# Performance work log

Hardware: AMD Instinct MI355X
Metric: run time of the kernel (lower is better)

Reference implementation:

```python
import jax, jax.numpy as jnp
from jax import lax
import numpy as np

D_MODEL = 1024
BATCH = 8
SEQ = 2048
DEPTH = 4
DEC_BATCH = 128
DEC_SEQ = 8
PAST_LEN = 16384

N_MIXERS = 2
EXPAND = 2
D_INNER = EXPAND * D_MODEL
HEAD_DIM = 64
N_HEADS = D_INNER // HEAD_DIM
N_GROUPS = 8
HEADS_PER_GROUP = N_HEADS // N_GROUPS
D_STATE = 128
CONV_WIDTH = 4
CONV_DIM = D_INNER + 2 * N_GROUPS * D_STATE
D_IN_PROJ = 2 * D_INNER + 2 * N_GROUPS * D_STATE + N_HEADS
CHUNK = 128
POOL_WIDTH = EXPAND * D_MODEL
POOL_WINDOWS = (2, 4, 8, 16)
N_POOL_GROUPS = len(POOL_WINDOWS)
POOL_GROUP_DIM = POOL_WIDTH // N_POOL_GROUPS
POOL_STATE = max(POOL_WINDOWS) - 1
N_SSD_LAYERS = (DEPTH + 1) // 2
N_POOL_LAYERS = DEPTH // 2
EPS = 1e-6


def rmsnorm(x, g):
    xf = x.astype(jnp.float32)
    return xf * lax.rsqrt(jnp.mean(xf * xf, axis=-1, keepdims=True) + EPS) * g.astype(jnp.float32)


def ssd_scan(x, dt, A, B, C, h0):
    b, L, H, P = x.shape
    T = min(CHUNK, L)
    nc = L // T
    G, R, N = N_GROUPS, HEADS_PER_GROUP, D_STATE
    x = x.reshape(b, nc, T, G, R, P)
    dt = dt.reshape(b, nc, T, G, R)
    B = B.reshape(b, nc, T, G, N)
    C = C.reshape(b, nc, T, G, N)
    acum = jnp.cumsum(dt * A.reshape(G, R), axis=2)
    seg = acum[:, :, :, None] - acum[:, :, None, :]
    mask = jnp.tril(jnp.ones((T, T), dtype=bool))[:, :, None, None]
    decay = jnp.where(mask, jnp.exp(jnp.where(mask, seg, 0.0)), 0.0)
    CB = jnp.einsum('bctgn,bcsgn->bctsg', C, B)
    xdt = x * dt[..., None]
    y_intra = jnp.einsum('bctsgr,bcsgrp->bctgrp', CB[..., None] * decay, xdt)
    decay_end = jnp.exp(acum[:, :, -1:] - acum)
    chunk_states = jnp.einsum('bctgn,bctgr,bctgrp->bcgrpn', B, decay_end, xdt)
    chunk_decay = jnp.exp(acum[:, :, -1])

    def step(h, inp):
        s, d = inp
        return d[..., None, None] * h + s, h

    h_final, h_prev = lax.scan(step, h0.reshape(b, G, R, P, N),
                               (jnp.moveaxis(chunk_states, 1, 0), jnp.moveaxis(chunk_decay, 1, 0)))
    h_prev = jnp.moveaxis(h_prev, 0, 1)
    y_inter = jnp.einsum('bctgn,bctgr,bcgrpn->bctgrp', C, jnp.exp(acum), h_prev)
    y = (y_intra + y_inter).reshape(b, L, H, P)
    return y, h_final.reshape(b, H, P, N)


def ssd_branch(h, conv_prev, ssm_prev, w_in, conv_w, conv_b, dt_bias, a_log, d_skip, norm_g, w_out):
    b, L, _ = h.shape
    zxbcdt = h @ w_in
    z = zxbcdt[..., :D_INNER]
    xbc = zxbcdt[..., D_INNER:D_INNER + CONV_DIM].astype(jnp.float32)
    dt_raw = zxbcdt[..., D_INNER + CONV_DIM:].astype(jnp.float32)
    xp = jnp.concatenate([conv_prev.astype(jnp.float32), xbc], axis=1)
    conv = conv_b.astype(jnp.float32) + sum(xp[:, k:k + L] * conv_w[k].astype(jnp.float32)
                                            for k in range(CONV_WIDTH))
    new_conv = xp[:, -(CONV_WIDTH - 1):]
    xbc_act = jax.nn.silu(conv)
    xs = xbc_act[..., :D_INNER].reshape(b, L, N_HEADS, HEAD_DIM)
    Bm = xbc_act[..., D_INNER:D_INNER + N_GROUPS * D_STATE].reshape(b, L, N_GROUPS, D_STATE)
    Cm = xbc_act[..., D_INNER + N_GROUPS * D_STATE:].reshape(b, L, N_GROUPS, D_STATE)
    dt = jax.nn.softplus(dt_raw + dt_bias.astype(jnp.float32))
    A = -jnp.exp(a_log.astype(jnp.float32))
    y, new_ssm = ssd_scan(xs, dt, A, Bm, Cm, ssm_prev.astype(jnp.float32))
    y = (y + d_skip.astype(jnp.float32)[:, None] * xs).reshape(b, L, D_INNER)
    gated = (y * jax.nn.silu(z.astype(jnp.float32))).reshape(b, L, N_GROUPS, D_INNER // N_GROUPS)
    gated = gated * lax.rsqrt(jnp.mean(gated * gated, axis=-1, keepdims=True) + EPS)
    gated = gated.reshape(b, L, D_INNER) * norm_g.astype(jnp.float32)
    return gated.astype(h.dtype) @ w_out, new_conv, new_ssm


def pool_branch(h, pool_prev, start_pos, w_in, w_group, ch_scale, w_out):
    b, L, _ = h.shape
    uz = h @ w_in
    u = uz[..., :POOL_WIDTH].astype(jnp.float32)
    z = uz[..., POOL_WIDTH:].astype(jnp.float32)
    up = jnp.concatenate([pool_prev.astype(jnp.float32), u], axis=1)
    cs = jnp.concatenate([jnp.zeros((b, 1, POOL_WIDTH), jnp.float32), jnp.cumsum(up, axis=1)], axis=1)
    off = POOL_STATE + 1
    pos = start_pos + jnp.arange(L)
    groups = []
    for g, w in enumerate(POOL_WINDOWS):
        sl = slice(g * POOL_GROUP_DIM, (g + 1) * POOL_GROUP_DIM)
        win_sum = cs[:, off:off + L, sl] - cs[:, off - w:off - w + L, sl]
        cnt = jnp.minimum(w, pos + 1).astype(jnp.float32)[None, :, None]
        groups.append(win_sum / cnt - u[..., sl])
    pooled = jnp.stack(groups, axis=2)
    mixed = jnp.einsum('blgc,gcd->blgd', pooled, w_group.astype(jnp.float32)).reshape(b, L, POOL_WIDTH)
    mixed = mixed * ch_scale.astype(jnp.float32) * jax.nn.silu(z)
    return mixed.astype(h.dtype) @ w_out, up[:, -POOL_STATE:]


def trunk(x, c, start_pos, ssm_in, conv_in, pool_in, ada_w, ada_b, norm_g,
          ssd_w_in, ssd_conv_w, ssd_conv_b, ssd_dt_bias, ssd_a_log, ssd_d, ssd_norm_g, ssd_w_out,
          pool_w_in, pool_w_group, pool_scale, pool_w_out, final_norm_g):
    new_ssm, new_conv, new_pool = [], [], []
    sc = jax.nn.silu(c.astype(jnp.float32))
    for i in range(DEPTH):
        mod = sc @ ada_w[i].astype(jnp.float32) + ada_b[i].astype(jnp.float32)
        shift, scale, gate = jnp.split(mod, 3, axis=-1)
        hn = (rmsnorm(x, norm_g[i]) * (1.0 + scale[:, None]) + shift[:, None]).astype(x.dtype)
        j = i // N_MIXERS
        if i % N_MIXERS == 0:
            out, cv, st = ssd_branch(hn, conv_in[j], ssm_in[j], ssd_w_in[j], ssd_conv_w[j], ssd_conv_b[j],
                                     ssd_dt_bias[j], ssd_a_log[j], ssd_d[j], ssd_norm_g[j], ssd_w_out[j])
            new_conv.append(cv)
            new_ssm.append(st)
        else:
            out, ps = pool_branch(hn, pool_in[j], start_pos, pool_w_in[j], pool_w_group[j],
                                  pool_scale[j], pool_w_out[j])
            new_pool.append(ps)
        x = (x.astype(jnp.float32) + (1.0 + gate[:, None]) * out.astype(jnp.float32)).astype(x.dtype)
    y = rmsnorm(x, final_norm_g).astype(x.dtype)
    return y, jnp.stack(new_ssm), jnp.stack(new_conv), jnp.stack(new_pool)


def setup_inputs(seed: int = 0) -> dict:
    key = jax.random.key(seed)
    ks = jax.random.split(key, 24)
    nrm = lambda k, shape, s: jax.random.normal(k, shape, jnp.float32) * s
    dt0 = jnp.exp(jax.random.uniform(ks[10], (N_SSD_LAYERS, N_HEADS), jnp.float32,
                                     np.log(1e-3), np.log(1e-1)))
    return {
        "x_prompt": nrm(ks[0], (BATCH, SEQ, D_MODEL), 1.0),
        "x_sample": nrm(ks[1], (DEC_BATCH, DEC_SEQ, D_MODEL), 1.0),
        "state_ssm": nrm(ks[2], (N_SSD_LAYERS, DEC_BATCH, N_HEADS, HEAD_DIM, D_STATE), 0.1),
        "state_conv": nrm(ks[3], (N_SSD_LAYERS, DEC_BATCH, CONV_WIDTH - 1, CONV_DIM), 1.0),
        "state_pool": nrm(ks[4], (N_POOL_LAYERS, DEC_BATCH, POOL_STATE, POOL_WIDTH), 1.0),
        "c_prompt": nrm(ks[5], (BATCH, D_MODEL), 1.0),
        "c_sample": nrm(ks[6], (DEC_BATCH, D_MODEL), 1.0),
        "ada_w": nrm(ks[7], (DEPTH, D_MODEL, 3 * D_MODEL), 0.1 * D_MODEL ** -0.5),
        "ada_b": nrm(ks[8], (DEPTH, 3 * D_MODEL), 0.02),
        "norm_g": 1.0 + nrm(ks[9], (DEPTH, D_MODEL), 0.02),
        "ssd_w_in": nrm(ks[11], (N_SSD_LAYERS, D_MODEL, D_IN_PROJ), D_MODEL ** -0.5),
        "ssd_conv_w": nrm(ks[12], (N_SSD_LAYERS, CONV_WIDTH, CONV_DIM), CONV_WIDTH ** -0.5),
        "ssd_conv_b": nrm(ks[13], (N_SSD_LAYERS, CONV_DIM), 0.02),
        "ssd_dt_bias": dt0 + jnp.log(-jnp.expm1(-dt0)),
        "ssd_a_log": jnp.log(jax.random.uniform(ks[14], (N_SSD_LAYERS, N_HEADS), jnp.float32, 1.0, 16.0)),
        "ssd_d": 1.0 + nrm(ks[15], (N_SSD_LAYERS, N_HEADS), 0.02),
        "ssd_norm_g": 1.0 + nrm(ks[16], (N_SSD_LAYERS, D_INNER), 0.02),
        "ssd_w_out": nrm(ks[17], (N_SSD_LAYERS, D_INNER, D_MODEL), D_INNER ** -0.5),
        "pool_w_in": nrm(ks[18], (N_POOL_LAYERS, D_MODEL, 2 * POOL_WIDTH), D_MODEL ** -0.5),
        "pool_w_group": nrm(ks[19], (N_POOL_LAYERS, N_POOL_GROUPS, POOL_GROUP_DIM, POOL_GROUP_DIM), POOL_GROUP_DIM ** -0.5),
        "pool_scale": 1.0 + nrm(ks[20], (N_POOL_LAYERS, POOL_WIDTH), 0.1),
        "pool_w_out": nrm(ks[21], (N_POOL_LAYERS, POOL_WIDTH, D_MODEL), POOL_WIDTH ** -0.5),
        "final_norm_g": 1.0 + nrm(ks[22], (D_MODEL,), 0.02),
    }


def reference(x_prompt, x_sample, state_ssm, state_conv, state_pool, c_prompt, c_sample,
              ada_w, ada_b, norm_g, ssd_w_in, ssd_conv_w, ssd_conv_b, ssd_dt_bias, ssd_a_log, ssd_d,
              ssd_norm_g, ssd_w_out, pool_w_in, pool_w_group, pool_scale, pool_w_out, final_norm_g):
    weights = (ada_w, ada_b, norm_g, ssd_w_in, ssd_conv_w, ssd_conv_b, ssd_dt_bias, ssd_a_log, ssd_d,
               ssd_norm_g, ssd_w_out, pool_w_in, pool_w_group, pool_scale, pool_w_out, final_norm_g)
    b = x_prompt.shape[0]
    ssm0 = jnp.zeros((N_SSD_LAYERS, b, N_HEADS, HEAD_DIM, D_STATE), jnp.float32)
    conv0 = jnp.zeros((N_SSD_LAYERS, b, CONV_WIDTH - 1, CONV_DIM), jnp.float32)
    pool0 = jnp.zeros((N_POOL_LAYERS, b, POOL_STATE, POOL_WIDTH), jnp.float32)
    y_prompt, ssm_p, conv_p, pool_p = trunk(x_prompt, c_prompt, 0, ssm0, conv0, pool0, *weights)
    y_sample, ssm_s, conv_s, pool_s = trunk(x_sample, c_sample, PAST_LEN, state_ssm, state_conv,
                                            state_pool, *weights)
    return (y_prompt, y_sample, ssm_p, conv_p, pool_p, ssm_s, conv_s, pool_s)
```

## Files before the change

### kernel.hip

```cpp
#include <hip/hip_runtime.h>
#include <hip/hip_cooperative_groups.h>
#include <cstdio>
namespace cg = cooperative_groups;

#ifndef REP_PROMPT
#define REP_PROMPT 1
#endif
#define LAS __attribute__((address_space(3)))
typedef unsigned short bf16_t;
typedef short bf16x8 __attribute__((ext_vector_type(8)));
typedef float f32x4 __attribute__((ext_vector_type(4)));
typedef float f32x16 __attribute__((ext_vector_type(16)));
typedef unsigned u32x4 __attribute__((ext_vector_type(4)));
typedef unsigned u32x2 __attribute__((ext_vector_type(2)));
typedef float f32x2 __attribute__((ext_vector_type(2)));

constexpr int MP = 16384, MT = 17408, DM = 1024;
constexpr int ZXW = 6144;
constexpr size_t O_SSM_P = 17825792, O_CONV_P = 22020096, O_POOL_P = 22216704, O_SSM_S = 22708224, O_CONV_S = 89817088, O_POOL_S = 92962816;

constexpr size_t WS_WT_SSD_IN = 0;
constexpr size_t WS_WT_SSD_OUT = WS_WT_SSD_IN + 2ull * 6400 * 1024 * 2;
constexpr size_t WS_WT_POOL_IN = WS_WT_SSD_OUT + 2ull * 1024 * 2048 * 2;
constexpr size_t WS_WT_POOL_G = WS_WT_POOL_IN + 2ull * 4096 * 1024 * 2;
constexpr size_t WS_WT_POOL_OUT = WS_WT_POOL_G + 2ull * 2048 * 512 * 2;
constexpr size_t WS_WT_ADA = WS_WT_POOL_OUT + 2ull * 1024 * 2048 * 2;
constexpr size_t WS_AC = WS_WT_ADA + 12288ull * 1024 * 2;
constexpr size_t WS_SHIFTA = WS_AC + 256ull * 1024 * 2;
constexpr size_t WS_MOD = WS_SHIFTA + 4ull * 256 * 1024 * 2;
constexpr size_t WS_SB = WS_MOD + 136ull * 12288 * 4;
constexpr size_t WS_APRIME = WS_SB + 4ull * 136 * 6400 * 4;
constexpr size_t WS_SSQ = WS_APRIME + 17408ull * 1024 * 2;
constexpr size_t WS_XW = WS_SSQ + 17408ull * 16 * 4;
constexpr size_t WS_ZX = WS_XW + 17408ull * 1024 * 4;
constexpr size_t WS_DTRAW = WS_ZX + 17408ull * 6144 * 2;
constexpr size_t WS_YG = WS_DTRAW + 17408ull * 32 * 4;
constexpr size_t WS_A2 = WS_YG + 17408ull * 2048 * 2;
constexpr size_t WS_BAR = WS_A2 + 17408ull * 2048 * 2;
constexpr size_t WS_PART = WS_BAR + 16384;
constexpr size_t WS_END = WS_PART + 2ull * 1024 * 1024 * 4;

constexpr int LDS_XB = 149760;
constexpr int LDS_BYTES = 149776;

struct WJob { const float* src; long long doff; int K, N, tiles_n, tile_begin; };
struct WTab { WJob wj[20]; int wtiles; int pad0; };
constexpr int NWJ = 20;
struct Params {
    const float* in[23];
    float* out;
    unsigned char* ws;
};

__device__ __forceinline__ unsigned cvt_pk_bf16(float lo, float hi) { unsigned r; asm("v_cvt_pk_bf16_f32 %0, %1, %2" : "=v"(r) : "v"(lo), "v"(hi)); return r; }
__device__ __forceinline__ float bf_lo(unsigned u) { return __uint_as_float(u << 16); }
__device__ __forceinline__ float bf_hi(unsigned u) { return __uint_as_float(u & 0xffff0000u); }
__device__ __forceinline__ float bf2f(bf16_t b) { return __uint_as_float(((unsigned)b) << 16); }
__device__ __forceinline__ float silu_f(float v) { return v * __builtin_amdgcn_rcpf(1.f + __expf(-v)); }
__device__ __forceinline__ f32x2 silu2(f32x2 v) { const f32x2 e = v * (-1.44269504f); f32x2 d; d.x = __builtin_amdgcn_exp2f(e.x); d.y = __builtin_amdgcn_exp2f(e.y); d = d + 1.f; f32x2 r; r.x = __builtin_amdgcn_rcpf(d.x); r.y = __builtin_amdgcn_rcpf(d.y); return v * r; }
__device__ __forceinline__ float softplus_f(float v) { return v > 20.f ? v : log1pf(__expf(v)); }
__device__ __forceinline__ int otid() { int t = threadIdx.x; asm volatile("" : "+v"(t)); return t; }
__device__ __forceinline__ int row_b(int r) { return r < MP ? (r >> 11) : 8 + ((r - MP) >> 3); }
__device__ __forceinline__ u32x4 pack8(f32x4 a, f32x4 b) { u32x4 r; r.x = cvt_pk_bf16(a.x, a.y); r.y = cvt_pk_bf16(a.z, a.w); r.z = cvt_pk_bf16(b.x, b.y); r.w = cvt_pk_bf16(b.z, b.w); return r; }

namespace pg8 {
constexpr int BM = 256, BK = 64, HALF = 128, HTB = HALF * BK * 2, STAGE_BYTES = 8 * HTB, NXCD = 8, WGM = 8;
__device__ __forceinline__ int lds_byte(int r, int c) { const int st = (r >> 4) * 2 + (c >> 5), rr = r & 15, cc = c & 31, ob = rr * 64 + cc * 2; return st * 1024 + (ob ^ (((ob >> 9) & 1) << 5)); }
__device__ __forceinline__ void stage_rc(int b, int& R, int& C) { const int st = b / 1024, sb = b % 1024, swz = sb ^ (((sb >> 9) & 1) << 5); R = (st >> 1) * 16 + swz / 64; C = (st & 1) * 32 + (swz % 64) / 2; }
__device__ __forceinline__ int perm32(int rho) { const int n = rho >> 4, i = rho & 15; return 8 * (i >> 2) + 4 * n + (i & 3); }

struct Unit { int pm, pn, q; const char* A; const char* B; };

__device__ __forceinline__ void static_unit(int L, int nM, int nN, int& pm, int& pn) {
    const int nwg = nM * nN;
    int wgid = L; { const int q = nwg / NXCD, r = nwg % NXCD, xcd = wgid % NXCD, off = wgid / NXCD; wgid = (xcd < r ? xcd * (q + 1) : r * (q + 1) + (xcd - r) * q) + off; }
    const int nig = WGM * nN, gid = wgid / nig, fm = gid * WGM, gsz = (nM - fm) < WGM ? (nM - fm) : WGM;
    pm = fm + ((wgid % nig) % gsz); pn = (wgid % nig) / gsz;
}
struct MainSched {
    int nM, nN, nwg, G, c, lda, ldb, K, gsh, single;
    const char* A; const char* Bt;
    __device__ void init(int M, int N, int K_, int lda_, int ldb_, const void* A_, const void* Bt_, int gsh_, int single_ = 0) {
        nM = M / BM; nN = N / BM; nwg = nM * nN; G = (int)gridDim.x; c = (int)blockIdx.x; lda = lda_; ldb = ldb_; K = K_; A = (const char*)A_; Bt = (const char*)Bt_; gsh = gsh_; single = single_;
    }
    __device__ bool next(int i, Unit& u) const {
        int koff = 0;
        if (single == 1) { if (i > 0 || c >= 16) return false; u.pm = 64 + (c >> 2); u.pn = c & 3; }
        else if (single == 2) { if (i > 0 || c >= 32) return false; u.pm = 64 + (c >> 3); u.pn = (c >> 1) & 3; koff = (c & 1) * K; }
        else { const long L = (long)i * G + c; if (L >= nwg) return false; static_unit((int)L, nM, nN, u.pm, u.pn); }
        u.q = single == 2 ? (c & 1) : 0;
        u.A = A + ((size_t)u.pm * BM * lda + (size_t)(u.pn >> gsh) * 512 + koff) * 2;
        u.B = Bt + ((size_t)u.pn * BM * ldb + koff) * 2;
        return true;
    }
    __device__ __forceinline__ void a_ready(const Unit&) const {}
};
struct InSched {
    int nN, nP, E, nskip, c, r0, cnt, lda, ldb, K;
    const char* A; const char* Bt; unsigned* tail; unsigned* tmo;
    __device__ void init(int N, const void* A_, const void* Bt_, unsigned* tail_, unsigned* tmo_) {
        nN = N / BM; nP = 64 * nN; c = (int)blockIdx.x; lda = 1024; ldb = 1024; K = 1024; A = (const char*)A_; Bt = (const char*)Bt_; tail = tail_; tmo = tmo_;
        nskip = tail_ != nullptr ? 32 : 0; E = nskip + 4 * nN; r0 = (tail_ != nullptr && c < 16) ? 2 : 0;
        const int tot = (nP - c + 255) / 256; cnt = tot - r0 > 0 ? tot - r0 : 0;
    }
    __device__ bool next(int i, Unit& u) const {
        if (i < cnt) static_unit((i + r0) * 256 + c, 64, nN, u.pm, u.pn);
        else {
            if (c < 16) return false;
            const int e = 255 - c + 240 * (i - cnt); if (e >= E) return false;
            if (e < nskip) static_unit(e < 16 ? e : 256 + (e - 16), 64, nN, u.pm, u.pn);
            else { const int sidx = e - nskip; u.pm = 64 + sidx / nN; u.pn = sidx - (sidx / nN) * nN; }
        }
        u.q = 0;
        u.A = A + (size_t)u.pm * BM * 1024 * 2; u.B = Bt + (size_t)u.pn * BM * 1024 * 2;
        return true;
    }
    __device__ __forceinline__ void a_ready(const Unit& u) const {
        if (tail == nullptr || u.pm < 64) return;
        if (threadIdx.x < 64) {
            unsigned polls = 0;
            while ((unsigned)__builtin_amdgcn_readfirstlane(__hip_atomic_load(tail, __ATOMIC_RELAXED, __HIP_MEMORY_SCOPE_AGENT)) < 16u) {
                __builtin_amdgcn_s_sleep(2);
                if ((++polls & 255u) == 0u) { if (__builtin_amdgcn_readfirstlane(__hip_atomic_load(tmo, __ATOMIC_RELAXED, __HIP_MEMORY_SCOPE_AGENT)) != 0u) break; if (polls > (1u << 22)) { if (threadIdx.x == 0) atomicAdd(tmo, 1u); break; } }
            }
            __builtin_amdgcn_fence(__ATOMIC_ACQUIRE, "agent");
            asm volatile("s_waitcnt vmcnt(0)" ::: "memory");
        }
        asm volatile("" ::: "memory"); __builtin_amdgcn_s_barrier(); asm volatile("" ::: "memory");
    }
};
struct SmallSched {
    int mode, G, c, lda, ldb, K;
    const char* A0; const char* ada; const char* ssd_in; const char* pool_in;
    __device__ bool next(int i, Unit& u) const {
        const long L = (long)i * G + c;
        u.pm = 0;
        if (mode == 0) { if (L >= 48) return false; u.pn = (int)L; u.q = 0; u.A = A0; u.B = ada + (size_t)u.pn * BM * 1024 * 2; return true; }
        if (L >= 82) return false;
        int l = (int)L, q, pn;
        if (l < 25) { q = 0; pn = l; } else if (l < 41) { q = 1; pn = l - 25; } else if (l < 66) { q = 2; pn = l - 41; } else { q = 3; pn = l - 66; }
        u.q = q; u.pn = pn; u.A = A0 + (size_t)q * 256 * 1024 * 2;
        u.B = ((q & 1) ? pool_in + (size_t)(q >> 1) * 4096 * 1024 * 2 : ssd_in + (size_t)(q >> 1) * 6400 * 1024 * 2) + (size_t)pn * BM * 1024 * 2;
        return true;
    }
    __device__ __forceinline__ void a_ready(const Unit&) const {}
};

template <class Epi, class Sched>
__device__ __forceinline__ void gemm_phase(LAS unsigned char* lds, const Sched& S, const Epi& E) {
    const int tid = otid(), wid = __builtin_amdgcn_readfirstlane(tid >> 6), lane = tid & 63, wr = wid >> 2, wc = wid & 3, fr = lane & 15, fq = lane >> 4;
    const int K = S.K, nt = K / BK;
    unsigned voffA[2], voffB[2];
#pragma unroll
    for (int i = 0; i < 2; ++i) { int R, C; stage_rc(tid * 16 + i * 8192, R, C); const int Rb = Epi::PERM ? ((R & ~31) + perm32(R & 31)) : R;
        voffA[i] = (unsigned)(R * S.lda + C) * 2u; voffB[i] = (unsigned)(Rb * S.ldb + C) * 2u; }
    const size_t kstep = (size_t)(BK * 2);
    const size_t hstepA = (size_t)HALF * S.lda * 2, hstepB = (size_t)HALF * S.ldb * 2;
    const unsigned ldsw = (unsigned)wid * 1024u;
    const int aoff = lds_byte(wr * 64 + fr, fq * 8), boff = lds_byte(wc * 32 + fr, fq * 8);
#define PG8_SA(b, h) (((b) * 2 + (h)) * HTB)
#define PG8_SB(b, h) ((4 + (b) * 2 + (h)) * HTB)
#define PG8_STAGE(bufoff, gbase, voff) do { _Pragma("unroll") for (int _i = 0; _i < 2; ++_i) \
        __builtin_amdgcn_global_load_lds((const unsigned*)((const char*)(gbase) + (voff)[_i]), (LAS unsigned*)(lds + (bufoff) + ldsw + _i * 8192), 16, 0, 0); } while (0)
#define PG8_LDA(dst, b, h) do { _Pragma("unroll") for (int m = 0; m < 4; ++m) _Pragma("unroll") for (int k = 0; k < 2; ++k) dst[m][k] = *(const LAS bf16x8*)(lds + PG8_SA(b, h) + aoff + m * 2048 + k * 1024); } while (0)
#define PG8_LDB(dst, b, h) do { _Pragma("unroll") for (int n = 0; n < 2; ++n) _Pragma("unroll") for (int k = 0; k < 2; ++k) dst[n][k] = *(const LAS bf16x8*)(lds + PG8_SB(b, h) + boff + n * 2048 + k * 1024); } while (0)
#define PG8_MMA(ai, bj, At, Bt) do { __builtin_amdgcn_s_setprio(1); _Pragma("unroll") for (int m = 0; m < 4; ++m) _Pragma("unroll") for (int n = 0; n < 2; ++n) _Pragma("unroll") for (int k = 0; k < 2; ++k) \
        acc[ai][bj][m][n] = __builtin_amdgcn_mfma_f32_16x16x32_bf16(Bt[n][k], At[m][k], acc[ai][bj][m][n], 0, 0, 0); __builtin_amdgcn_s_setprio(0); } while (0)
#define PG8_WAIT_V(n) asm volatile("s_waitcnt vmcnt(" #n ")" ::: "memory")
#define PG8_WAIT_L(n) asm volatile("s_waitcnt lgkmcnt(" #n ")" ::: "memory")
#define PG8_BAR __builtin_amdgcn_s_barrier()
#define PG8_SCHED __builtin_amdgcn_sched_barrier(0)
    Unit cur, nxt; int ui = 0;
    if (!S.next(0, cur)) return;
    f32x4 acc[2][2][4][2];
#pragma unroll
    for (int a = 0; a < 2; ++a)
#pragma unroll
        for (int b = 0; b < 2; ++b)
#pragma unroll
            for (int m = 0; m < 4; ++m)
#pragma unroll
                for (int n = 0; n < 2; ++n) acc[a][b][m][n] = (f32x4){0.f, 0.f, 0.f, 0.f};
    bf16x8 At[4][2], B0[2][2], B1[2][2];
    const char* cA = cur.A; const char* cB = cur.B;
    S.a_ready(cur);
    PG8_STAGE(PG8_SB(0, 0), cB, voffB); PG8_STAGE(PG8_SA(0, 0), cA, voffA); PG8_STAGE(PG8_SB(0, 1), cB + hstepB, voffB); PG8_STAGE(PG8_SA(0, 1), cA + hstepA, voffA);
    if (wr == 1) PG8_BAR;
    PG8_WAIT_V(4); PG8_BAR;
    PG8_STAGE(PG8_SB(1, 0), cB + kstep, voffB); PG8_STAGE(PG8_SA(1, 0), cA + kstep, voffA); PG8_STAGE(PG8_SB(1, 1), cB + hstepB + kstep, voffB);
    PG8_WAIT_V(6); PG8_BAR;
    for (;;) {
        const bool has_next = S.next(ui + 1, nxt);
        const char* nA = has_next ? nxt.A : cA; const char* nB = has_next ? nxt.B : cB;
// ... 309 lines not shown
                u32x2 o; o.x = cvt_pk_bf16(a.x, a.y); o.y = cvt_pk_bf16(a.z, a.w);
                *(u32x2*)(ap + (size_t)r * DM + c) = o;
                u32x2 ox; ox.x = cvt_pk_bf16(xv.x, xv.y); ox.y = cvt_pk_bf16(xv.z, xv.w);
                *(u32x2*)(xwb + (size_t)r * DM + c) = ox;
            }
#pragma unroll
            for (int o = 1; o < 64; o <<= 1) ss += __shfl_xor(ss, o);
            if (lane == 0) ssq[r] = ss;
        }
    }
}

__device__ void phase_final(const Params& p, int r_begin, int r_end, int blk0, bool fold) {
    if ((int)blockIdx.x < blk0) return;
    const int tid_ = otid(), lane = tid_ & 63, wv = ((int)blockIdx.x - blk0) * 8 + (tid_ >> 6), nw = ((int)gridDim.x - blk0) * 8;
    const bf16_t* xw = (const bf16_t*)(p.ws + WS_XW);
    const float* ssq = (const float*)(p.ws + WS_SSQ) + 4 * 17408;
    const float* fg = p.in[22];
    for (int r0 = r_begin + wv * 2; r0 < r_end; r0 += nw * 2) {
        f32x4 x[2][4];
#pragma unroll
        for (int h = 0; h < 2; ++h)
#pragma unroll
            for (int q = 0; q < 4; ++q) { const u32x2 v = *(const u32x2*)(xw + (size_t)(r0 + h) * DM + q * 256 + lane * 4); x[h][q] = (f32x4){bf_lo(v.x), bf_hi(v.x), bf_lo(v.y), bf_hi(v.y)}; }
#pragma unroll
        for (int h = 0; h < 2; ++h) {
            const int r = r0 + h;
            float sq = ssq[r];
            if (fold) {
                const float* p0 = (const float*)(p.ws + WS_PART) + (size_t)(r - MP) * 1024, *p1 = p0 + (size_t)1024 * 1024;
                const float* gt = (const float*)(p.ws + WS_MOD) + (size_t)row_b(r) * 12288 + 3 * 3072 + 2048;
                sq = 0.f;
#pragma unroll
                for (int q = 0; q < 4; ++q) {
                    const int c = q * 256 + lane * 4;
                    const f32x4 a = *(const f32x4*)(p0 + c) + *(const f32x4*)(p1 + c), gg = *(const f32x4*)(gt + c) + 1.f;
                    x[h][q] = x[h][q] + gg * a;
                    sq += (x[h][q].x * x[h][q].x + x[h][q].y * x[h][q].y) + (x[h][q].z * x[h][q].z + x[h][q].w * x[h][q].w);
                }
#pragma unroll
                for (int o = 1; o < 64; o <<= 1) sq += __shfl_xor(sq, o);
            }
            const float rstd = rsqrtf(sq * (1.f / 1024.f) + 1e-6f);
#pragma unroll
            for (int q = 0; q < 4; ++q) {
                const int c = q * 256 + lane * 4;
                const f32x4 g = *(const f32x4*)(fg + c);
                *(f32x4*)(p.out + (size_t)r * DM + c) = x[h][q] * rstd * g;
            }
        }
    }
}

__device__ void phase_ssdnorm(const Params& p, int j) {
    const int tid_ = otid(), lane = tid_ & 63, wv = blockIdx.x * 8 + (tid_ >> 6), nw = gridDim.x * 8;
    const bf16_t* yg = (const bf16_t*)(p.ws + WS_YG);
    bf16_t* a2 = (bf16_t*)(p.ws + WS_A2);
    const float* ng = p.in[16] + (size_t)j * 2048;
    for (int r0 = wv * 2; r0 < MT; r0 += nw * 2) {
        u32x4 vv[2][4];
#pragma unroll
        for (int h = 0; h < 2; ++h)
#pragma unroll
            for (int q = 0; q < 4; ++q) vv[h][q] = *(const u32x4*)(yg + (size_t)(r0 + h) * 2048 + q * 512 + lane * 8);
#pragma unroll
        for (int h = 0; h < 2; ++h)
#pragma unroll
            for (int q = 0; q < 4; ++q) {
                const int c = q * 512 + lane * 8;
                const u32x4 v = vv[h][q];
                f32x4 a, b;
                a.x = bf_lo(v.x); a.y = bf_hi(v.x); a.z = bf_lo(v.y); a.w = bf_hi(v.y); b.x = bf_lo(v.z); b.y = bf_hi(v.z); b.z = bf_lo(v.w); b.w = bf_hi(v.w);
                float ss = (a.x * a.x + a.y * a.y) + (a.z * a.z + a.w * a.w) + (b.x * b.x + b.y * b.y) + (b.z * b.z + b.w * b.w);
#pragma unroll
                for (int o = 1; o < 32; o <<= 1) ss += __shfl_xor(ss, o);
                const float rstd = rsqrtf(ss * (1.f / 256.f) + 1e-6f);
                const f32x4 g0 = *(const f32x4*)(ng + c), g1 = *(const f32x4*)(ng + c + 4);
                *(u32x4*)(a2 + (size_t)(r0 + h) * 2048 + c) = pack8(a * rstd * g0, b * rstd * g1);
            }
    }
}

__device__ void phase_pool(const Params& p, int j) {
    const bf16_t* uz = (const bf16_t*)(p.ws + WS_ZX);
    bf16_t* pooled = (bf16_t*)(p.ws + WS_YG);
    const int gt = blockIdx.x * 512 + otid(), nth = gridDim.x * 512;
    for (int u = gt; u < 131072 + 32768; u += nth) {
        int cv, row0, t0, R; const float* prev = nullptr; bool prompt;
        if (u < 131072) { cv = u & 255; const int run = (u >> 8) & 63, b = u >> 14; row0 = b * 2048; t0 = run * 32; R = 32; prompt = true; }
        else { const int v = u - 131072; cv = v & 255; const int b = v >> 8; row0 = MP + b * 8; t0 = 0; R = 8; prompt = false; prev = p.in[4] + ((size_t)(j * 128 + b) * 15) * 2048; }
        const int c = cv * 8, w = 2 << (c >> 9);
        float s[8];
#pragma unroll
        for (int i = 0; i < 8; ++i) s[i] = 0.f;
        auto getu = [&](int tt, float (&o)[8]) {
            if (tt >= 0) {
                const u32x4 v = *(const u32x4*)(uz + (size_t)(row0 + tt) * 4096 + c);
                o[0] = bf_lo(v.x); o[1] = bf_hi(v.x); o[2] = bf_lo(v.y); o[3] = bf_hi(v.y); o[4] = bf_lo(v.z); o[5] = bf_hi(v.z); o[6] = bf_lo(v.w); o[7] = bf_hi(v.w);
            } else if (!prompt) {
                const float* pp = prev + (size_t)(15 + tt) * 2048 + c;
                const f32x4 a = *(const f32x4*)pp, b = *(const f32x4*)(pp + 4);
                o[0] = a.x; o[1] = a.y; o[2] = a.z; o[3] = a.w; o[4] = b.x; o[5] = b.y; o[6] = b.z; o[7] = b.w;
            } else {
#pragma unroll
                for (int i = 0; i < 8; ++i) o[i] = 0.f;
            }
        };
        for (int i = 1; i < w; ++i) {
            float o[8]; getu(t0 - i, o);
#pragma unroll
            for (int k = 0; k < 8; ++k) s[k] += o[k];
        }
        for (int tb = t0; tb < t0 + R; tb += 4) {
            float cur[4][8], old[4][8];
#pragma unroll
            for (int k = 0; k < 4; ++k) { getu(tb + k, cur[k]); getu(tb + k - w + 1, old[k]); }
#pragma unroll
            for (int k = 0; k < 4; ++k) {
                const int t = tb + k;
                const float inv = 1.f / (float)(prompt ? min(w, t + 1) : w);
                f32x4 a, b;
#pragma unroll
                for (int i = 0; i < 8; ++i) s[i] += cur[k][i];
                a.x = s[0] * inv - cur[k][0]; a.y = s[1] * inv - cur[k][1]; a.z = s[2] * inv - cur[k][2]; a.w = s[3] * inv - cur[k][3];
                b.x = s[4] * inv - cur[k][4]; b.y = s[5] * inv - cur[k][5]; b.z = s[6] * inv - cur[k][6]; b.w = s[7] * inv - cur[k][7];
                *(u32x4*)(pooled + (size_t)(row0 + t) * 2048 + c) = pack8(a, b);
#pragma unroll
                for (int i = 0; i < 8; ++i) s[i] -= old[k][i];
            }
        }
    }
    for (int i = gt; i < (8 + 128) * 15 * 256; i += nth) {
        const int cv = i & 255, k = (i >> 8) % 15, sq = (i >> 8) / 15, ch = cv * 8;
        f32x4 a, b2;
        float* dst;
        bool from_state = false; size_t urow = 0;
        if (sq < 8) { urow = (size_t)(sq * 2048 + 2033 + k); dst = p.out + O_POOL_P + ((size_t)(j * 8 + sq) * 15 + k) * 2048 + ch; }
        else { const int bb = sq - 8; dst = p.out + O_POOL_S + ((size_t)(j * 128 + bb) * 15 + k) * 2048 + ch; if (k < 7) from_state = true; else urow = (size_t)(MP + bb * 8 + k - 7); }
        if (from_state) { const float* sp = p.in[4] + ((size_t)(j * 128 + (sq - 8)) * 15 + 8 + k) * 2048 + ch; a = *(const f32x4*)sp; b2 = *(const f32x4*)(sp + 4); }
        else { const u32x4 v = *(const u32x4*)(uz + urow * 4096 + ch); a = (f32x4){bf_lo(v.x), bf_hi(v.x), bf_lo(v.y), bf_hi(v.y)}; b2 = (f32x4){bf_lo(v.z), bf_hi(v.z), bf_lo(v.w), bf_hi(v.w)}; }
        *(f32x4*)dst = a; *(f32x4*)(dst + 4) = b2;
    }
}

constexpr int RS = 272;
constexpr int L_XT = 0, L_BN = 17408, L_BT = 52224, L_CN = 87040, L_HB = 121856, L_SM = 139264, L_CW = 143360;
__device__ __forceinline__ int xt_addr(int pr, int t) { return L_XT + pr * RS + ((((t >> 3) ^ (pr >> 1)) & 15) << 4) + (t & 7) * 2; }
__device__ __forceinline__ int bt_addr(int n, int t) { return L_BT + n * RS + ((((t >> 3) ^ (n >> 3)) & 15) << 4) + (t & 7) * 2; }
__device__ __forceinline__ f32x16 mfma32(bf16x8 a, bf16x8 b, f32x16 c) { return __builtin_amdgcn_mfma_f32_32x32x16_bf16(a, b, c, 0, 0, 0); }

#define OPQ(x) asm volatile("" : "+v"(x))
__device__ void ssd_prompt_item(const Params& p, int j, int b, int h, LAS unsigned char* lds) {
    const int tid0 = otid(), wid = __builtin_amdgcn_readfirstlane(tid0 >> 6), g = h >> 2;
    const char* zxc = (const char*)(p.ws + WS_ZX);
    const char* dtc = (const char*)(p.ws + WS_DTRAW);
    char* ygc = (char*)(p.ws + WS_YG);
    const int rowbase = b * 2048;
    LAS float* cw = (LAS float*)(lds + L_CW);
    const float Ah = -__expf(p.in[14][j * 32 + h]), Dh = p.in[15][j * 32 + h], dtb = p.in[13][j * 32 + h];
    const bool roleB = wid < 4;
    const int qq = wid >> 1, tt = qq ^ (qq >> 1), pt = wid & 1, hp = wid & 1, hn = wid >> 1;

    __syncthreads();
    if (tid0 < 320) {
        const int ch = tid0 < 64 ? h * 64 + tid0 : (tid0 < 192 ? 2048 + g * 128 + (tid0 - 64) : 3072 + g * 128 + (tid0 - 192));
#pragma unroll
        for (int k = 0; k < 4; ++k) cw[k * 320 + tid0] = p.in[11][((size_t)j * 4 + k) * 4096 + ch];
// ... 388 lines not shown
            const unsigned og = xb_add(&bar[XB_TOP], 1u);
            const unsigned tg = og / nx;
            if (og + 1u == (tg + 1u) * nx) xb_add(&bar[XB_TOPGEN], 1u);
            else XB_SPIN(xb_ld(&bar[XB_TOPGEN]) == tg, bar);
            __builtin_amdgcn_fence(__ATOMIC_ACQUIRE, "agent");
            xb_add(&bar[XB_XGEN(b.x)], 1u);
            asm volatile("s_waitcnt vmcnt(0)" ::: "memory");
        } else {
            XB_SPIN(xb_ld(&bar[XB_XGEN(b.x)]) == gen, bar);
            __builtin_amdgcn_fence(__ATOMIC_ACQUIRE, "agent");
            asm volatile("s_waitcnt vmcnt(0)" ::: "memory");
        }
    }
    __syncthreads();
}

#ifndef REP_PREP0
#define REP_PREP0 1
#endif
#ifndef REP_SMALL
#define REP_SMALL 1
#endif
#ifndef REP_GGRP
#define REP_GGRP 1
#endif
#ifndef REP_GGRP
#define REP_GGRP 1
#endif
#ifndef REP_SYNC
#define REP_SYNC 1
#endif
#ifndef REP_SCAN
#define REP_SCAN 1
#endif
#ifndef REP_GIN
#define REP_GIN 1
#endif
#ifndef REP_GOUT
#define REP_GOUT 1
#endif
#ifndef REP_ELEM
#define REP_ELEM 1
#endif
#define GSYNC() do { for (int _r = 0; _r < REP_SYNC; ++_r) xcd_barrier(xb); } while (0)
__global__ __launch_bounds__(512, 2) void hybrid_fwd(const float* i0, const float* i1, const float* i2, const float* i3, const float* i4, const float* i5, const float* i6, const float* i7,
        const float* i8, const float* i9, const float* i10, const float* i11, const float* i12, const float* i13, const float* i14, const float* i15, const float* i16, const float* i17,
        const float* i18, const float* i19, const float* i20, const float* i21, const float* i22, float* outp, unsigned char* wsp, WTab wt) {
    Params p;
    p.in[0] = i0; p.in[1] = i1; p.in[2] = i2; p.in[3] = i3; p.in[4] = i4; p.in[5] = i5; p.in[6] = i6; p.in[7] = i7; p.in[8] = i8; p.in[9] = i9; p.in[10] = i10; p.in[11] = i11;
    p.in[12] = i12; p.in[13] = i13; p.in[14] = i14; p.in[15] = i15; p.in[16] = i16; p.in[17] = i17; p.in[18] = i18; p.in[19] = i19; p.in[20] = i20; p.in[21] = i21; p.in[22] = i22;
    p.out = outp; p.ws = wsp;
    extern __shared__ __attribute__((aligned(16))) unsigned char smem[];
    LAS unsigned char* lds = (LAS unsigned char*)smem;
    cg::grid_group grid = cg::this_grid();
    unsigned char* ws = p.ws;
    volatile LAS unsigned* xst = (volatile LAS unsigned*)(lds + LDS_XB);
    if (threadIdx.x == 0) { xst[0] = 0u; xst[1] = 0u; }
    __syncthreads();
    const XcdBarrier xb = xcd_barrier_post((unsigned*)(ws + WS_BAR), xst);

    phase_prep0(p, wt, lds, 0, wt.wj[8].tile_begin, 0, true);
    if (wt.wtiles < 0) grid.sync();
    xcd_barrier(xb);
#pragma unroll 1
    for (int mode_ = 0; mode_ < 2 * REP_SMALL; ++mode_) {
        const int mode = mode_ % 2;
        pg8::SmallSched S; S.mode = mode; S.G = (int)gridDim.x; S.c = (int)blockIdx.x; S.lda = 1024; S.ldb = 1024; S.K = 1024;
        S.A0 = (const char*)(ws + (mode == 0 ? WS_AC : WS_SHIFTA)); S.ada = (const char*)(ws + WS_WT_ADA); S.ssd_in = (const char*)(ws + WS_WT_SSD_IN); S.pool_in = (const char*)(ws + WS_WT_POOL_IN);
        EpiSmall E; E.mode = mode; E.mod = (float*)(ws + WS_MOD); E.ada_b = p.in[8]; E.shiftA = (bf16_t*)(ws + WS_SHIFTA); E.sb = (float*)(ws + WS_SB);
#ifndef NO_GSMALL
        pg8::gemm_phase<EpiSmall, pg8::SmallSched>(lds, S, E);
#endif
        if (mode == 0) phase_prep0(p, wt, lds, wt.wj[8].tile_begin, wt.wtiles, 48, false);
        else phase_xprep(p, 82);
        GSYNC();
    }
    unsigned* tailw = (unsigned*)(ws + WS_BAR) + 3584;
    unsigned* tmow = (unsigned*)(ws + WS_BAR) + XB_TMO;
#pragma unroll 1
    for (int layer = 0; layer < 4; ++layer) {
        const int j = layer >> 1; const bool ssd = (layer & 1) == 0;
        {
            pg8::InSched S;
            S.init(ssd ? 6400 : 4096, ws + WS_APRIME, ssd ? ws + WS_WT_SSD_IN + (size_t)j * 6400 * 1024 * 2 : ws + WS_WT_POOL_IN + (size_t)j * 4096 * 1024 * 2, layer > 0 ? tailw + 64 * (layer - 1) : nullptr, tmow);
            EpiIn E; E.ssq = (const float*)(ws + WS_SSQ) + (size_t)layer * 17408; E.sb = (const float*)(ws + WS_SB) + (size_t)layer * 136 * 6400; E.out = (bf16_t*)(ws + WS_ZX);
            E.ldo = ssd ? ZXW : 4096; E.nbf = ssd ? ZXW : 4096; E.dtraw = ssd ? (float*)(ws + WS_DTRAW) : nullptr;
            for (int rep = 0; rep < REP_GIN; ++rep) pg8::gemm_phase<EpiIn, pg8::InSched>(lds, S, E);
        }
        GSYNC();
        if (ssd) { for (int rep = 0; rep < REP_SCAN; ++rep) phase_scan(p, j, lds); } else { for (int rep = 0; rep < REP_ELEM; ++rep) phase_pool(p, j); }
        GSYNC();
        if (ssd) { for (int rep = 0; rep < REP_ELEM; ++rep) phase_ssdnorm(p, j); }
        else {
            pg8::MainSched S; S.init(MT, 2048, 512, 2048, 512, ws + WS_YG, ws + WS_WT_POOL_G + (size_t)j * 2048 * 512 * 2, 1);
            EpiGrp E; E.uz = (const bf16_t*)(ws + WS_ZX); E.chs = p.in[20] + (size_t)j * 2048; E.out = (bf16_t*)(ws + WS_A2);
            for (int rep = 0; rep < REP_GGRP; ++rep) pg8::gemm_phase<EpiGrp, pg8::MainSched>(lds, S, E);
        }
        GSYNC();
#pragma unroll 1
        for (int part = 0; part < 2; ++part) {
            const bool splitk = (part == 1 && layer == 3);
            pg8::MainSched S; S.init(part == 0 ? MP : MT, 1024, splitk ? 1024 : 2048, 2048, 2048, ws + WS_A2, ssd ? ws + WS_WT_SSD_OUT + (size_t)j * 1024 * 2048 * 2 : ws + WS_WT_POOL_OUT + (size_t)j * 1024 * 2048 * 2, 30, splitk ? 2 : part);
            EpiOut E; E.xw = (bf16_t*)(ws + WS_XW);
            E.modl = (const float*)(ws + WS_MOD) + (size_t)layer * 3072; E.ng_next = layer < 3 ? p.in[9] + (size_t)(layer + 1) * 1024 : nullptr;
            E.aprime = (bf16_t*)(ws + WS_APRIME); E.ssq = (float*)(ws + WS_SSQ) + (size_t)(layer + 1) * 17408;
            E.part = splitk ? (float*)(ws + WS_PART) : nullptr;
            pg8::gemm_phase<EpiOut, pg8::MainSched>(lds, S, E);
            if (part == 0) GSYNC();
        }
        if (blockIdx.x < 16) {
            asm volatile("s_waitcnt vmcnt(0)" ::: "memory");
            __syncthreads();
            if (threadIdx.x == 0) { __builtin_amdgcn_fence(__ATOMIC_RELEASE, "agent"); asm volatile("s_waitcnt vmcnt(0)" ::: "memory"); __hip_atomic_fetch_add(tailw + 64 * layer, 1u, __ATOMIC_RELAXED, __HIP_MEMORY_SCOPE_AGENT); }
        }
    }
    phase_final(p, 0, MP, 32, false);
    GSYNC();
    phase_final(p, MP, MT, 0, true);
}

extern "C" void kernel_launch(void* const* d_in, const int* in_sizes, int n_in, void* d_out, int out_size, void* d_ws, size_t ws_size, hipStream_t stream) {
    static int grid = 0;
    if (grid == 0) {
        if (n_in != 23 || ws_size < WS_END) { fprintf(stderr, "kernel_launch: unexpected n_in %d or ws_size %zu (need %zu)\n", n_in, ws_size, (size_t)WS_END); grid = -1; return; }
        int dev = 0, cus = 0, per_cu = 0;
        hipGetDevice(&dev);
        hipDeviceGetAttribute(&cus, hipDeviceAttributeMultiprocessorCount, dev);
        if (hipFuncSetAttribute((const void*)hybrid_fwd, hipFuncAttributeMaxDynamicSharedMemorySize, LDS_BYTES) != hipSuccess) { fprintf(stderr, "kernel_launch: hipFuncSetAttribute failed\n"); grid = -1; return; }
        if (hipOccupancyMaxActiveBlocksPerMultiprocessor(&per_cu, (const void*)hybrid_fwd, 512, LDS_BYTES) != hipSuccess || per_cu < 1) { fprintf(stderr, "kernel_launch: occupancy query gave %d\n", per_cu); (void)hipGetLastError(); per_cu = 1; }
        if (cus < 256) { fprintf(stderr, "kernel_launch: needs a 256-CU device (got %d CUs)\n", cus); grid = -1; return; }
        grid = 256;
    }
    if (grid < 0) return;
    WTab wt{};
    unsigned char* ws = (unsigned char*)d_ws;
    int nj = 0, tb = 0;
    auto add = [&](int srci, long long soff, size_t dst_off, int K, int N, int Npad) {
        WJob& w = wt.wj[nj++]; w.src = (const float*)d_in[srci] + soff; w.doff = (long long)dst_off; w.K = K; w.N = N; w.tiles_n = Npad / 64; w.tile_begin = tb; tb += (K / 64) * (Npad / 64);
    };
    for (int i = 0; i < 4; ++i) add(7, (long long)i * 1024 * 3072, WS_WT_ADA + (size_t)i * 3072 * 1024 * 2, 1024, 3072, 3072);
    for (int j = 0; j < 2; ++j) add(10, (long long)j * 1024 * 6176, WS_WT_SSD_IN + (size_t)j * 6400 * 1024 * 2, 1024, 6176, 6400);
    for (int j = 0; j < 2; ++j) add(18, (long long)j * 1024 * 4096, WS_WT_POOL_IN + (size_t)j * 4096 * 1024 * 2, 1024, 4096, 4096);
    for (int j = 0; j < 2; ++j) add(17, (long long)j * 2048 * 1024, WS_WT_SSD_OUT + (size_t)j * 1024 * 2048 * 2, 2048, 1024, 1024);
    for (int j = 0; j < 2; ++j) add(21, (long long)j * 2048 * 1024, WS_WT_POOL_OUT + (size_t)j * 1024 * 2048 * 2, 2048, 1024, 1024);
    for (int q = 0; q < 8; ++q) add(19, (long long)q * 512 * 512, WS_WT_POOL_G + (size_t)q * 512 * 512 * 2, 512, 512, 512);
    wt.wtiles = tb;
    if (hipMemsetAsync(ws + WS_BAR, 0, 16384, stream) != hipSuccess) { fprintf(stderr, "kernel_launch: memset of the barrier words failed\n"); return; }
    const float* ip[23]; for (int i = 0; i < 23; ++i) ip[i] = (const float*)d_in[i];
    float* outp = (float*)d_out;
    void* args[26];
    for (int i = 0; i < 23; ++i) args[i] = (void*)&ip[i];
    args[23] = (void*)&outp; args[24] = (void*)&ws; args[25] = (void*)&wt;
    hipError_t e = hipLaunchCooperativeKernel((const void*)hybrid_fwd, dim3(grid), dim3(512), args, LDS_BYTES, stream);
    if (e != hipSuccess) fprintf(stderr, "cooperative launch failed: %s (grid %d)\n", hipGetErrorString(e), grid);
}
```

Measured before the change: 2.235 ms.

## Split pool group GEMM into prompt and decode parts with tail-only barrier

The pooling layer's group GEMM is split into a prompt part followed by a grid sync and a small decode-tail part. The tail part runs on only the first 16 or 32 blocks, which coordinate through an atomic counter instead of a full grid barrier. The pool in-projection output moves to a separate UZ buffer, likely so the next in-GEMM can overlap without clobbering it. Layer 2's in-GEMM also defers more skip rounds before waiting on the tail. This aims to cut grid-wide sync stalls on the small decode tail, at the cost of extra workspace and spin-wait complexity.

```diff
diff --git a/kernel.hip b/kernel.hip
--- a/kernel.hip
+++ b/kernel.hip
@@ -38,7 +38,8 @@
 constexpr size_t WS_A2 = WS_YG + 17408ull * 2048 * 2;
 constexpr size_t WS_BAR = WS_A2 + 17408ull * 2048 * 2;
 constexpr size_t WS_PART = WS_BAR + 16384;
-constexpr size_t WS_END = WS_PART + 2ull * 1024 * 1024 * 4;
+constexpr size_t WS_UZ = WS_PART + 2ull * 1024 * 1024 * 4;
+constexpr size_t WS_END = WS_UZ + 17408ull * 4096 * 2;
 
 constexpr int LDS_XB = 149760;
 constexpr int LDS_BYTES = 149776;
@@ -78,14 +79,15 @@
     pm = fm + ((wgid % nig) % gsz); pn = (wgid % nig) / gsz;
 }
 struct MainSched {
-    int nM, nN, nwg, G, c, lda, ldb, K, gsh, single;
+    int nM, nN, nwg, G, c, lda, ldb, K, gsh, single, ntail;
     const char* A; const char* Bt;
     __device__ void init(int M, int N, int K_, int lda_, int ldb_, const void* A_, const void* Bt_, int gsh_, int single_ = 0) {
-        nM = M / BM; nN = N / BM; nwg = nM * nN; G = (int)gridDim.x; c = (int)blockIdx.x; lda = lda_; ldb = ldb_; K = K_; A = (const char*)A_; Bt = (const char*)Bt_; gsh = gsh_; single = single_;
+        nM = M / BM; nN = N / BM; nwg = nM * nN; G = (int)gridDim.x; c = (int)blockIdx.x; lda = lda_; ldb = ldb_; K = K_; A = (const char*)A_; Bt = (const char*)Bt_; gsh = gsh_; single = single_; ntail = 16;
     }
     __device__ bool next(int i, Unit& u) const {
         int koff = 0;
         if (single == 1) { if (i > 0 || c >= 16) return false; u.pm = 64 + (c >> 2); u.pn = c & 3; }
+        else if (single == 3) { const int per = 32 / ntail; if (c >= ntail || i >= per) return false; const int sx_ = c * per + i; u.pm = 64 + (sx_ >> 3); u.pn = sx_ & 7; }
         else if (single == 2) { if (i > 0 || c >= 32) return false; u.pm = 64 + (c >> 3); u.pn = (c >> 1) & 3; koff = (c & 1) * K; }
         else { const long L = (long)i * G + c; if (L >= nwg) return false; static_unit((int)L, nM, nN, u.pm, u.pn); }
         u.q = single == 2 ? (c & 1) : 0;
@@ -98,9 +100,9 @@
 struct InSched {
     int nN, nP, E, nskip, c, r0, cnt, lda, ldb, K;
     const char* A; const char* Bt; unsigned* tail; unsigned* tmo;
-    __device__ void init(int N, const void* A_, const void* Bt_, unsigned* tail_, unsigned* tmo_) {
+    __device__ void init(int N, const void* A_, const void* Bt_, unsigned* tail_, unsigned* tmo_, int skip_rounds = 2) {
         nN = N / BM; nP = 64 * nN; c = (int)blockIdx.x; lda = 1024; ldb = 1024; K = 1024; A = (const char*)A_; Bt = (const char*)Bt_; tail = tail_; tmo = tmo_;
-        nskip = tail_ != nullptr ? 32 : 0; E = nskip + 4 * nN; r0 = (tail_ != nullptr && c < 16) ? 2 : 0;
+        nskip = tail_ != nullptr ? 16 * skip_rounds : 0; E = nskip + 4 * nN; r0 = (tail_ != nullptr && c < 16) ? skip_rounds : 0;
         const int tot = (nP - c + 255) / 256; cnt = tot - r0 > 0 ? tot - r0 : 0;
     }
     __device__ bool next(int i, Unit& u) const {
@@ -108,7 +110,7 @@
         else {
             if (c < 16) return false;
             const int e = 255 - c + 240 * (i - cnt); if (e >= E) return false;
-            if (e < nskip) static_unit(e < 16 ? e : 256 + (e - 16), 64, nN, u.pm, u.pn);
+            if (e < nskip) static_unit((e >> 4) * 256 + (e & 15), 64, nN, u.pm, u.pn);
             else { const int sidx = e - nskip; u.pm = 64 + sidx / nN; u.pn = sidx - (sidx / nN) * nN; }
         }
         u.q = 0;
@@ -584,7 +586,7 @@
 }
 
 __device__ void phase_pool(const Params& p, int j) {
-    const bf16_t* uz = (const bf16_t*)(p.ws + WS_ZX);
+    const bf16_t* uz = (const bf16_t*)(p.ws + WS_UZ);
     bf16_t* pooled = (bf16_t*)(p.ws + WS_YG);
     const int gt = blockIdx.x * 512 + otid(), nth = gridDim.x * 512;
     for (int u = gt; u < 131072 + 32768; u += nth) {
@@ -1139,23 +1141,40 @@
         const int j = layer >> 1; const bool ssd = (layer & 1) == 0;
         {
             pg8::InSched S;
-            S.init(ssd ? 6400 : 4096, ws + WS_APRIME, ssd ? ws + WS_WT_SSD_IN + (size_t)j * 6400 * 1024 * 2 : ws + WS_WT_POOL_IN + (size_t)j * 4096 * 1024 * 2, layer > 0 ? tailw + 64 * (layer - 1) : nullptr, tmow);
-            EpiIn E; E.ssq = (const float*)(ws + WS_SSQ) + (size_t)layer * 17408; E.sb = (const float*)(ws + WS_SB) + (size_t)layer * 136 * 6400; E.out = (bf16_t*)(ws + WS_ZX);
+            S.init(ssd ? 6400 : 4096, ws + WS_APRIME, ssd ? ws + WS_WT_SSD_IN + (size_t)j * 6400 * 1024 * 2 : ws + WS_WT_POOL_IN + (size_t)j * 4096 * 1024 * 2, layer > 0 ? tailw + 64 * (layer - 1) : nullptr, tmow, layer == 2 ? 4 : 2);
+            EpiIn E; E.ssq = (const float*)(ws + WS_SSQ) + (size_t)layer * 17408; E.sb = (const float*)(ws + WS_SB) + (size_t)layer * 136 * 6400; E.out = (bf16_t*)(ws + (ssd ? WS_ZX : WS_UZ));
             E.ldo = ssd ? ZXW : 4096; E.nbf = ssd ? ZXW : 4096; E.dtraw = ssd ? (float*)(ws + WS_DTRAW) : nullptr;
             for (int rep = 0; rep < REP_GIN; ++rep) pg8::gemm_phase<EpiIn, pg8::InSched>(lds, S, E);
         }
         GSYNC();
         if (ssd) { for (int rep = 0; rep < REP_SCAN; ++rep) phase_scan(p, j, lds); } else { for (int rep = 0; rep < REP_ELEM; ++rep) phase_pool(p, j); }
         GSYNC();
-        if (ssd) { for (int rep = 0; rep < REP_ELEM; ++rep) phase_ssdnorm(p, j); }
-        else {
-            pg8::MainSched S; S.init(MT, 2048, 512, 2048, 512, ws + WS_YG, ws + WS_WT_POOL_G + (size_t)j * 2048 * 512 * 2, 1);
-            EpiGrp E; E.uz = (const bf16_t*)(ws + WS_ZX); E.chs = p.in[20] + (size_t)j * 2048; E.out = (bf16_t*)(ws + WS_A2);
-            for (int rep = 0; rep < REP_GGRP; ++rep) pg8::gemm_phase<EpiGrp, pg8::MainSched>(lds, S, E);
-        }
-        GSYNC();
+        if (ssd) { for (int rep = 0; rep < REP_ELEM; ++rep) phase_ssdnorm(p, j); GSYNC(); }
+        const int ntail = layer == 3 ? 32 : 16;
 #pragma unroll 1
         for (int part = 0; part < 2; ++part) {
+            if (!ssd) {
+                pg8::MainSched S; S.init(part == 0 ? MP : MT, 2048, 512, 2048, 512, ws + WS_YG, ws + WS_WT_POOL_G + (size_t)j * 2048 * 512 * 2, 1, part == 0 ? 0 : 3); S.ntail = ntail;
+                EpiGrp E; E.uz = (const bf16_t*)(ws + WS_UZ); E.chs = p.in[20] + (size_t)j * 2048; E.out = (bf16_t*)(ws + WS_A2);
+                pg8::gemm_phase<EpiGrp, pg8::MainSched>(lds, S, E);
+                if (part == 0) GSYNC();
+                else if ((int)blockIdx.x < ntail) {
+                    unsigned* gc = tailw + 64 * (4 + layer);
+                    asm volatile("s_waitcnt vmcnt(0)" ::: "memory");
+                    __syncthreads();
+                    if (threadIdx.x == 0) {
+                        __builtin_amdgcn_fence(__ATOMIC_RELEASE, "agent"); asm volatile("s_waitcnt vmcnt(0)" ::: "memory");
+                        __hip_atomic_fetch_add(gc, 1u, __ATOMIC_RELAXED, __HIP_MEMORY_SCOPE_AGENT);
+                        unsigned polls = 0;
+                        while (__hip_atomic_load(gc, __ATOMIC_RELAXED, __HIP_MEMORY_SCOPE_AGENT) < (unsigned)ntail) {
+                            __builtin_amdgcn_s_sleep(2);
+                            if ((++polls & 255u) == 0u) { if (__hip_atomic_load(tmow, __ATOMIC_RELAXED, __HIP_MEMORY_SCOPE_AGENT) != 0u) break; if (polls > (1u << 22)) { atomicAdd(tmow, 1u); break; } }
+                        }
+                        __builtin_amdgcn_fence(__ATOMIC_ACQUIRE, "agent"); asm volatile("s_waitcnt vmcnt(0)" ::: "memory");
+                    }
+                    __syncthreads();
+                }
+            }
             const bool splitk = (part == 1 && layer == 3);
             pg8::MainSched S; S.init(part == 0 ? MP : MT, 1024, splitk ? 1024 : 2048, 2048, 2048, ws + WS_A2, ssd ? ws + WS_WT_SSD_OUT + (size_t)j * 1024 * 2048 * 2 : ws + WS_WT_POOL_OUT + (size_t)j * 1024 * 2048 * 2, 30, splitk ? 2 : part);
             EpiOut E; E.xw = (bf16_t*)(ws + WS_XW);
```

New measurement: 2.201 ms. About the same (-1.5%).
